# Performance work log

Hardware: AMD Instinct MI355X
Metric: run time of the kernel (lower is better)

## Reference

```python
import jax, jax.numpy as jnp
from jax import lax
import numpy as np

D_MODEL = 1024
BATCH = 8
SEQ = 2048
DEPTH = 2
DEC_BATCH = 128
DEC_SEQ = 1
PAST_LEN = 16384

N_EVEN = (DEPTH + 1) // 2
N_ODD = DEPTH // 2
CONV_CH = D_MODEL // 2
CONV_K = 31
DN_HEAD_DIM = 128
DN_HEADS = (D_MODEL // 2) // DN_HEAD_DIM
DN_WIDTH = DN_HEADS * DN_HEAD_DIM
QKV_CH = 3 * DN_WIDTH
SC_K = 4
DN_CHUNK = 64
EVEN_IN = 3 * CONV_CH + QKV_CH + DN_WIDTH + 2 * DN_HEADS
EVEN_MIX = CONV_CH + DN_WIDTH
EVEN_SPLITS = (CONV_CH, 2 * CONV_CH, 3 * CONV_CH, 3 * CONV_CH + QKV_CH,
               3 * CONV_CH + QKV_CH + DN_WIDTH, 3 * CONV_CH + QKV_CH + DN_WIDTH + DN_HEADS)
POOL_WINDOWS = (2, 4, 8, 16)
POOL_WIDTH = D_MODEL
POOL_GROUP = POOL_WIDTH // len(POOL_WINDOWS)
POOL_BUF = max(POOL_WINDOWS) - 1
N_MEM = 256
XA_HEADS = 4
XA_HEAD_DIM = D_MODEL // XA_HEADS
XA_WIDTH = XA_HEADS * XA_HEAD_DIM
EPS = 1e-6


def rms_norm(x, g):
    xf = x.astype(jnp.float32)
    y = xf * lax.rsqrt(jnp.mean(xf * xf, axis=-1, keepdims=True) + EPS)
    return y.astype(x.dtype) * g.astype(x.dtype)


def layer_norm(x, g, b):
    xf = x.astype(jnp.float32)
    xc = xf - jnp.mean(xf, axis=-1, keepdims=True)
    y = xc * lax.rsqrt(jnp.mean(xc * xc, axis=-1, keepdims=True) + EPS)
    return y.astype(x.dtype) * g.astype(x.dtype) + b.astype(x.dtype)


def l2_normalize(x):
    return x * lax.rsqrt(jnp.sum(x * x, axis=-1, keepdims=True) + EPS)


def causal_depthwise_conv(x, buf, w):
    k_len, ch = w.shape
    xp = jnp.concatenate([buf.astype(x.dtype), x], axis=1)
    y = lax.conv_general_dilated(xp, w.astype(x.dtype)[:, None, :], window_strides=(1,), padding='VALID',
                                 dimension_numbers=('NWC', 'WIO', 'NWC'), feature_group_count=ch)
    return y, xp[:, xp.shape[1] - (k_len - 1):]


def gated_delta_chunked(q, k, v, g, beta, s0):
    b, t, h, dk = q.shape
    dv = v.shape[-1]
    c = DN_CHUNK
    n = t // c

    def blocks(a):
        return jnp.moveaxis(a.reshape((b, n, c, h) + a.shape[3:]), 3, 1)

    q, k, v, g, beta = blocks(q * dk ** -0.5), blocks(k), blocks(v), blocks(g), blocks(beta)
    gc = jnp.cumsum(g, axis=-1)
    incl = jnp.tril(jnp.ones((c, c), dtype=bool))
    strict = jnp.tril(jnp.ones((c, c), dtype=bool), -1)
    diff = gc[..., :, None] - gc[..., None, :]
    decay = jnp.where(incl, jnp.exp(jnp.where(incl, diff, 0.0)), 0.0)
    kb = k * beta[..., None]
    a_low = jnp.where(strict, jnp.einsum('bhnid,bhnjd->bhnij', kb, k) * decay, 0.0)
    rhs = jnp.concatenate([v * beta[..., None], kb * jnp.exp(gc)[..., None]], axis=-1)
    sol = lax.linalg.triangular_solve(a_low + jnp.eye(c, dtype=a_low.dtype), rhs, left_side=True,
                                      lower=True, unit_diagonal=True)
    u, w = sol[..., :dv], sol[..., dv:]
    qk = jnp.where(incl, jnp.einsum('bhnid,bhnjd->bhnij', q, k) * decay, 0.0)
    q_dec = q * jnp.exp(gc)[..., None]
    k_dec = k * jnp.exp(gc[..., -1:] - gc)[..., None]
    g_last = jnp.exp(gc[..., -1])

    def step(s, xs):
        u_n, w_n, qd_n, kd_n, qk_n, gl_n = xs
        v_new = u_n - jnp.einsum('bhcd,bhde->bhce', w_n, s)
        o_n = jnp.einsum('bhcd,bhde->bhce', qd_n, s) + jnp.einsum('bhcj,bhje->bhce', qk_n, v_new)
        s = s * gl_n[..., None, None] + jnp.einsum('bhcd,bhce->bhde', kd_n, v_new)
        return s, o_n

    xs = tuple(jnp.moveaxis(a, 2, 0) for a in (u, w, q_dec, k_dec, qk, g_last))
    s_fin, o = lax.scan(step, s0, xs)
    o = jnp.transpose(o, (1, 0, 3, 2, 4)).reshape(b, t, h, dv)
    return o, s_fin


def gated_delta_recurrent(q, k, v, g, beta, s0):
    q = q * q.shape[-1] ** -0.5

    def step(s, xs):
        q_t, k_t, v_t, g_t, b_t = xs
        s = s * jnp.exp(g_t)[..., None, None]
        v_new = (v_t - jnp.einsum('bhd,bhde->bhe', k_t, s)) * b_t[..., None]
        s = s + jnp.einsum('bhd,bhe->bhde', k_t, v_new)
        return s, jnp.einsum('bhd,bhde->bhe', q_t, s)

    xs = tuple(jnp.moveaxis(a, 1, 0) for a in (q, k, v, g, beta))
    s_fin, o = lax.scan(step, s0, xs)
    return jnp.moveaxis(o, 0, 1), s_fin


def even_mixer(h, conv_buf, qkv_buf, s0, w_in, dw_w, dw_b, ln_g, ln_b, sc_w, a_log, dt_bias, dn_g, w_out,
               recurrent):
    b, t, _ = h.shape
    p = h @ w_in
    glu_val, glu_gate, gate_a, qkv, z, beta_l, a_l = jnp.split(p, EVEN_SPLITS, axis=-1)
    c, conv_buf_new = causal_depthwise_conv(glu_val * jax.nn.sigmoid(glu_gate), conv_buf, dw_w)
    c = jax.nn.silu(layer_norm(c + dw_b.astype(c.dtype), ln_g, ln_b))
    a_out = c * jax.nn.silu(gate_a)
    qkv_c, qkv_buf_new = causal_depthwise_conv(qkv, qkv_buf, sc_w)
    qkv_c = jax.nn.silu(qkv_c).astype(jnp.float32).reshape(b, t, 3, DN_HEADS, DN_HEAD_DIM)
    q = l2_normalize(qkv_c[:, :, 0])
    k = l2_normalize(qkv_c[:, :, 1])
    v = qkv_c[:, :, 2]
    beta = jax.nn.sigmoid(beta_l.astype(jnp.float32))
    g = -jnp.exp(a_log.astype(jnp.float32)) * jax.nn.softplus(a_l.astype(jnp.float32) + dt_bias.astype(jnp.float32))
    delta = gated_delta_recurrent if recurrent else gated_delta_chunked
    o, s_new = delta(q, k, v, g, beta, s0.astype(jnp.float32))
    o = rms_norm(o, dn_g) * jax.nn.silu(z.astype(jnp.float32).reshape(b, t, DN_HEADS, DN_HEAD_DIM))
    b_out = o.reshape(b, t, DN_WIDTH).astype(h.dtype)
    y = jnp.concatenate([a_out, b_out], axis=-1) @ w_out
    return y, conv_buf_new, qkv_buf_new, s_new.astype(s0.dtype)


def causal_multiscale_pool(u, buf, start_pos):
    b, t, ch = u.shape
    up = jnp.concatenate([buf.astype(u.dtype), u], axis=1)
    cs = jnp.cumsum(up.astype(jnp.float32), axis=1)
    cs = jnp.concatenate([jnp.zeros((b, 1, ch), jnp.float32), cs], axis=1)
    pos = start_pos + jnp.arange(t)
    end = cs[:, POOL_BUF + 1:POOL_BUF + 1 + t]
    means = []
    for gi, win in enumerate(POOL_WINDOWS):
        sl = slice(gi * POOL_GROUP, (gi + 1) * POOL_GROUP)
        begin = cs[:, POOL_BUF + 1 - win:POOL_BUF + 1 - win + t, sl]
        cnt = jnp.minimum(pos + 1, win).astype(jnp.float32)
        means.append((end[..., sl] - begin) / cnt[None, :, None])
    pooled = jnp.concatenate(means, axis=-1) - u.astype(jnp.float32)
    return pooled.astype(u.dtype), up[:, up.shape[1] - POOL_BUF:]


def odd_mixer(h, pool_buf, w_in, w_pool, b_pool, scale, w_out, start_pos):
    b, t, _ = h.shape
    u, gate = jnp.split(h @ w_in, 2, axis=-1)
    pooled, buf_new = causal_multiscale_pool(u, pool_buf, start_pos)
    z = jnp.einsum('btgc,gcd->btgd', pooled.reshape(b, t, len(POOL_WINDOWS), POOL_GROUP), w_pool) + b_pool
    z = z.reshape(b, t, POOL_WIDTH) * scale * jax.nn.silu(gate)
    return z @ w_out, buf_new


def memory_cross_attention(h, mk, mv, wq, wo):
    b, t, _ = h.shape
    q = (h @ wq).reshape(b, t, XA_HEADS, XA_HEAD_DIM)
    s = jnp.einsum('bthd,bmhd->bhtm', q, mk.astype(q.dtype)).astype(jnp.float32) * XA_HEAD_DIM ** -0.5
    pr = jax.nn.softmax(s, axis=-1).astype(q.dtype)
    o = jnp.einsum('bhtm,bmhd->bthd', pr, mv.astype(q.dtype)).reshape(b, t, XA_WIDTH)
    return o @ wo


def trunk(x, conv_bufs, qkv_bufs, dn_states, pool_bufs, mem_k, mem_v, prm, start_pos, recurrent):
    new_conv, new_qkv, new_dn, new_pool = [], [], [], []
    for l in range(DEPTH):
        h = rms_norm(x, prm['norm_mix'][l])
        if l % 2 == 0:
            e = l // 2
            y, cb, qb, st = even_mixer(h, conv_bufs[e], qkv_bufs[e], dn_states[e], prm['w_in_even'][e],
                                       prm['dw_w'][e], prm['dw_b'][e], prm['ln_a_g'][e], prm['ln_a_b'][e],
                                       prm['sc_w'][e], prm['a_log'][e], prm['dt_bias'][e],
                                       prm['dn_norm_g'][e], prm['w_out_even'][e], recurrent)
            new_conv.append(cb)
            new_qkv.append(qb)
            new_dn.append(st)
        else:
            o = l // 2
            y, pb = odd_mixer(h, pool_bufs[o], prm['w_in_odd'][o], prm['w_pool'][o], prm['b_pool'][o],
                              prm['pool_scale'][o], prm['w_out_odd'][o], start_pos)
            new_pool.append(pb)
        x = x + y
        h = rms_norm(x, prm['norm_xattn'][l])
        x = x + memory_cross_attention(h, mem_k[l], mem_v[l], prm['w_xq'][l], prm['w_xo'][l])
    y = rms_norm(x, prm['norm_final'])
    return y, jnp.stack(new_conv), jnp.stack(new_qkv), jnp.stack(new_dn), jnp.stack(new_pool)


def setup_inputs(seed: int = 0) -> dict:
    key = jax.random.key(seed)
    ks = jax.random.split(key, 40)

    def nrm(k, shape, scale):
        return jax.random.normal(k, shape, jnp.float32) * scale

    dt = jnp.exp(jax.random.uniform(ks[20], (N_EVEN, DN_HEADS), jnp.float32, np.log(1e-3), np.log(1e-1)))
    return {
        'x_prompt': nrm(ks[0], (BATCH, SEQ, D_MODEL), 1.0),
        'x_sample': nrm(ks[1], (DEC_BATCH, DEC_SEQ, D_MODEL), 1.0),
        'state_conv_a': nrm(ks[2], (N_EVEN, DEC_BATCH, CONV_K - 1, CONV_CH), 0.5),
        'state_qkv_conv': nrm(ks[3], (N_EVEN, DEC_BATCH, SC_K - 1, QKV_CH), 1.0),
        'state_delta': nrm(ks[4], (N_EVEN, DEC_BATCH, DN_HEADS, DN_HEAD_DIM, DN_HEAD_DIM), 0.1),
        'state_pool': nrm(ks[5], (N_ODD, DEC_BATCH, POOL_BUF, POOL_WIDTH), 1.0),
        'cache_mem_k': nrm(ks[6], (DEPTH, DEC_BATCH, N_MEM, XA_HEADS, XA_HEAD_DIM), 1.0),
        'cache_mem_v': nrm(ks[7], (DEPTH, DEC_BATCH, N_MEM, XA_HEADS, XA_HEAD_DIM), 1.0),
        'mem_prompt': nrm(ks[8], (BATCH, N_MEM, D_MODEL), 1.0),
        'norm_mix': 1.0 + nrm(ks[9], (DEPTH, D_MODEL), 0.02),
# ... rest of the reference not shown
```

## Files before the change

### kernel.hip

```cpp
#include <hip/hip_runtime.h>
#include <hip/hip_cooperative_groups.h>
#include <cstdio>
namespace cg = cooperative_groups;

#define DI __device__ __forceinline__
typedef unsigned short bfr;
using bf16x8 = __attribute__((ext_vector_type(8))) short;
using f32x16 = __attribute__((ext_vector_type(16))) float;
typedef __bf16 bf2_t __attribute__((ext_vector_type(2)));
typedef float fl2_t __attribute__((ext_vector_type(2)));
typedef unsigned u32x4 __attribute__((ext_vector_type(4)));
#define MFMA32(a, b, c) __builtin_amdgcn_mfma_f32_32x32x16_bf16((a), (b), (c), 0, 0, 0)

constexpr int NROW = 16512;
constexpr int NPR = 16384;
constexpr int DM = 1024;
constexpr int EIN = 3592, EINP = 3584;
constexpr float EPSF = 1e-6f;

constexpr size_t O_Y = 0;
constexpr size_t O_CONVP = 16777216 + 131072;
constexpr size_t O_QKVP = O_CONVP + 122880;
constexpr size_t O_DELTAP = O_QKVP + 36864;
constexpr size_t O_POOLP = O_DELTAP + 524288;
// ... 272 lines not shown
  const int t = tt - 32;
  if (tt < 928) {
    int kt = tt / 58, nt = tt % 58;
    transpose_tile(p.w_in_even, EIN, p.WtInE, 3712, kt * 64, nt * 64, sm, EIN);
  } else if (t < 1152) {
    int u = t - 896;
    transpose_tile(p.w_out_even, 1024, p.WtOutE, 1024, (u >> 4) * 64, (u & 15) * 64, sm);
  } else if (t < 1664) {
    int u = t - 1152;
    transpose_tile(p.w_in_odd, 2048, p.WtInO, 2048, (u >> 5) * 64, (u & 31) * 64, sm);
  } else if (t < 1728) {
    int u = t - 1664, g = u >> 4, v = u & 15;
    transpose_tile(p.w_pool + (size_t)g * 65536, 256, p.WtPool + (size_t)g * 65536, 256, (v >> 2) * 64, (v & 3) * 64, sm);
  } else if (t < 1984) {
    int u = t - 1728;
    transpose_tile(p.w_out_odd, 1024, p.WtOutO, 1024, (u >> 4) * 64, (u & 15) * 64, sm);
  } else {
    int u = t - 1984, m = u >> 8, v = u & 255;
    int which = m >> 1, l = m & 1;
    const float* src = (which == 0 ? p.w_xq : which == 1 ? p.w_xk : which == 2 ? p.w_xv : p.w_xo) + (size_t)l * 1048576;
    bfr* dst = (which == 0 ? p.WtXq : which == 1 ? p.WtXk : which == 2 ? p.WtXv : p.WtXo) + (size_t)l * 1048576;
    transpose_tile(src, 1024, dst, 1024, (v >> 4) * 64, (v & 15) * 64, sm);
  }
}
DI int transpose_early(int i) { return i < 928 ? i : (2016 + 512) + (i - 928); }
DI int transpose_late(int i) { return i < 1600 ? 928 + i : (2016 + 1536) + (i - 1600); }

DI void phase_prep(const Params& p, char* smem) {
  float* sm = (float*)smem;
  for (int i = blockIdx.x; i < 1952; i += gridDim.x) transpose_item(p, transpose_early(i), sm);
  {
    for (int i = blockIdx.x * 256 + threadIdx.x; i < 4 * NROW; i += gridDim.x * 256) p.SS[i] = 0.f;
    const int n4 = 2048 * 1024 / 4;
    for (int i = blockIdx.x * 256 + threadIdx.x; i < n4; i += gridDim.x * 256) {
      float4 v = ((const float4*)p.mem_prompt)[i];
      uint2 o;
      o.x = pack2(v.x, v.y);
      o.y = pack2(v.z, v.w);
      ((uint2*)p.MPB)[i] = o;
    }
  }
  {
    const int lane = threadIdx.x & 63, wid = threadIdx.x >> 6;
    float* wT = (float*)smem;
    for (int i = opaque_tid(); i < 2048; i += 256) {
      const int k = i >> 1, hf = i & 1;
      float4 w = *(const float4*)(p.w_in_even + (size_t)k * EIN + EINP + hf * 4);
      wT[(hf * 4 + 0) * 1024 + k] = w.x; wT[(hf * 4 + 1) * 1024 + k] = w.y;
      wT[(hf * 4 + 2) * 1024 + k] = w.z; wT[(hf * 4 + 3) * 1024 + k] = w.w;
    }
    __syncthreads();
    for (int row = blockIdx.x * 4 + wid; row < NROW; row += gridDim.x * 4) {
      const float* xr = row < NPR ? p.x_prompt + (size_t)row * DM : p.x_sample + (size_t)(row - NPR) * DM;
      float4 v[4];
      float ss = 0.f;
#pragma unroll
      for (int j = 0; j < 4; ++j) {
        v[j] = ((const float4*)xr)[j * 64 + lane];
        ss += v[j].x * v[j].x + v[j].y * v[j].y + v[j].z * v[j].z + v[j].w * v[j].w;
      }
      ss = wave_sum(ss);
      float inv = rsqrtf(ss * (1.0f / 1024.0f) + EPSF);
      float part[8];
#pragma unroll
      for (int c = 0; c < 8; ++c) part[c] = 0.f;
#pragma unroll
      for (int j = 0; j < 4; ++j) {
        float4 g = ((const float4*)p.norm_mix)[j * 64 + lane];
        uint2 o;
        const float h0 = v[j].x * inv * g.x, h1 = v[j].y * inv * g.y, h2 = v[j].z * inv * g.z, h3 = v[j].w * inv * g.w;
        o.x = pack2(h0, h1);
        o.y = pack2(h2, h3);
        ((uint2*)(p.H + (size_t)row * DM))[j * 64 + lane] = o;
#pragma unroll
        for (int c = 0; c < 8; ++c) {
          float4 w = ((const float4*)(wT + c * 1024))[j * 64 + lane];
          part[c] += h0 * w.x + h1 * w.y + h2 * w.z + h3 * w.w;
        }
      }
#pragma unroll
      for (int c = 0; c < 8; ++c) part[c] = wave_sum(part[c]);
      if (lane == 0) {
        float4 a = {part[0], part[1], part[2], part[3]}, b = {part[4], part[5], part[6], part[7]};
        ((float4*)(p.BGR + (size_t)row * 8))[0] = a;
        ((float4*)(p.BGR + (size_t)row * 8))[1] = b;
      }
    }
    __syncthreads();
  }
}

DI void phase_rmsnorm(const Params& p, const float* g) {
  const int lane = threadIdx.x & 63, wid = threadIdx.x >> 6;
  for (int row = blockIdx.x * 4 + wid; row < NROW; row += gridDim.x * 4) {
    const float* xr = p.X + (size_t)row * DM;
    float4 v[4];
    float ss = 0.f;
#pragma unroll
    for (int j = 0; j < 4; ++j) {
      v[j] = ((const float4*)xr)[j * 64 + lane];
      ss += v[j].x * v[j].x + v[j].y * v[j].y + v[j].z * v[j].z + v[j].w * v[j].w;
    }
    ss = wave_sum(ss);
    float inv = rsqrtf(ss * (1.0f / 1024.0f) + EPSF);
#pragma unroll
    for (int j = 0; j < 4; ++j) {
      float4 gg = ((const float4*)g)[j * 64 + lane];
      uint2 o;
      o.x = pack2(v[j].x * inv * gg.x, v[j].y * inv * gg.y);
      o.y = pack2(v[j].z * inv * gg.z, v[j].w * inv * gg.w);
      ((uint2*)(p.H + (size_t)row * DM))[j * 64 + lane] = o;
    }
  }
}

DI void phase_final_norm(const Params& p) {
  const float* ss = p.SS + 3 * NROW;
  for (int i = blockIdx.x * 256 + threadIdx.x; i < NROW * 256; i += gridDim.x * 256) {
    const int row = i >> 8, c4 = i & 255;
    float4 v = ((const float4*)p.X)[i];
    float4 g = ((const float4*)p.norm_final)[c4];
    const float inv = rsqrtf(ss[row] * (1.0f / 1024.0f) + EPSF);
    float4 o = {v.x * inv * g.x, v.y * inv * g.y, v.z * inv * g.z, v.w * inv * g.w};
    ((float4*)(p.out + O_Y))[i] = o;
  }
}

DI void phase_gemm_in_even(const Params& p, char* smem) {
  const int NT1 = 128 * 14, NT2 = 4 * 64;
  {
    bfr* PB = p.PB;
    gemm_sample<false>(p.H, 1024, p.WtInE, 3712, 1024, EINP, smem,
                       [=](int row, int col, float v) -> float { PB[(size_t)row * EINP + col] = f2bf(v); return 0.f; },
                       [=](int, float) {});
  }
  for (int t = blockIdx.x; t < NT1 + NT2; t += gridDim.x) {
    if (t < NT1) {
      int mt = t / 14, nt = t % 14;
      bfr* PB = p.PB;
      gemm_tile<1024>(p.H, p.WtInE, 3712, 1024, mt * 128, nt * 256, smem,
                [=](int row, int col, float v) { PB[(size_t)row * EINP + col] = f2bf(v); });
    } else {
      int u = t - NT1, gsel = u >> 6, v = u & 63, mt = v >> 2, nt = v & 3;
      int isv = gsel >> 1, l = gsel & 1;
      if (!isv) {
        float* o = p.out + O_MEMK + (size_t)l * 2097152;
        bfr* kb = p.KB + (size_t)l * 2097152;
        gemm_tile<1024>(p.MPB, p.WtXk + (size_t)l * 1048576, 1024, 1024, mt * 128, nt * 256, smem,
                  [=](int row, int col, float v) {
                    o[(size_t)row * 1024 + col] = v;
                    kb[(size_t)row * 1024 + col] = f2bf(v);
                  });
      } else {
        float* o = p.out + O_MEMV + (size_t)l * 2097152;
        bfr* vt = p.VT + (size_t)l * 2097152;
        gemm_tile<1024>(p.MPB, p.WtXv + (size_t)l * 1048576, 1024, 1024, mt * 128, nt * 256, smem,
                  [=](int row, int col, float v) {
                    o[(size_t)row * 1024 + col] = v;
                    const int ml = row & 15;
                    const int rowpart = (row >> 8) * 262144 + ((row & 255) >> 4) * 512 + ((ml >> 2) & 1) * 256 + (((ml >> 3) << 2) | (ml & 3));
                    const int colpart = (col >> 8) * 65536 + ((col & 255) >> 5) * 8192 + (col & 31) * 8;
                    vt[rowpart + colpart] = f2bf(v);
                  });
      }
    }
  }
}

template <bool IS_P, bool EDGE>
DI void qkv_token(const Params& p, int row, int lane) {
  const int t = row & 2047, b = row >> 11, s = row - NPR;
#pragma unroll 6
  for (int grp = 0; grp < 12; ++grp) {
    const int ch = grp * 128 + lane * 2;
    float x0[4], x1[4];
    if (IS_P) {
      unsigned u[4];
#pragma unroll
      for (int j = 0; j < 4; ++j) {
        const int rc = (!EDGE || t - 3 + j >= 0) ? (row - 3 + j) : row;
        u[j] = *(const unsigned*)(p.PB + (size_t)rc * EINP + 1536 + ch);
      }
#pragma unroll
      for (int j = 0; j < 4; ++j) {
        const bool ok = (!EDGE || t - 3 + j >= 0);
        x0[j] = ok ? bflo(u[j]) : 0.f;
        x1[j] = ok ? bfhi(u[j]) : 0.f;
      }
    } else {
#pragma unroll
      for (int j = 0; j < 3; ++j) {
        float2 f = *(const float2*)(p.state_qkv_conv + ((size_t)s * 3 + j) * 1536 + ch);
        x0[j] = f.x; x1[j] = f.y;
      }
      unsigned u = *(const unsigned*)(p.PB + (size_t)row * EINP + 1536 + ch);
      x0[3] = bflo(u); x1[3] = bfhi(u);
    }
    float a0 = 0.f, a1 = 0.f;
#pragma unroll
    for (int j = 0; j < 4; ++j) {
      float2 w = *(const float2*)(p.sc_w + (size_t)j * 1536 + ch);
      a0 += w.x * x0[j]; a1 += w.y * x1[j];
    }
    float y0 = siluf_(a0), y1 = siluf_(a1);
    if (grp < 8) {
      float ss = wave_sum(y0 * y0 + y1 * y1);
      float inv = rsqrtf(ss + EPSF);
      if (grp < 4) inv *= 0.08838834764831845f;
      y0 *= inv; y1 *= inv;
    }
    float2 o = {y0, y1};
    *(float2*)(p.QKV + (size_t)row * 1536 + ch) = o;
    if (IS_P) {
      if (t >= 2045) {
        float2 c = {x0[3], x1[3]};
        *(float2*)(p.out + O_QKVP + ((size_t)b * 3 + (t - 2045)) * 1536 + ch) = c;
      }
    } else {
      float2 c0 = {x0[1], x1[1]}, c1 = {x0[2], x1[2]}, c2 = {x0[3], x1[3]};
      *(float2*)(p.out + O_QKVS + ((size_t)s * 3 + 0) * 1536 + ch) = c0;
      *(float2*)(p.out + O_QKVS + ((size_t)s * 3 + 1) * 1536 + ch) = c1;
      *(float2*)(p.out + O_QKVS + ((size_t)s * 3 + 2) * 1536 + ch) = c2;
    }
  }
  if (lane < 4) {
    float bl = p.BGR[(size_t)row * 8 + lane], al = p.BGR[(size_t)row * 8 + 4 + lane];
    float beta = sigmoidf_(bl);
    float xx = al + p.dt_bias[lane];
    float sp = xx > 20.f ? xx : log1pf(__expf(xx));
    float g = -__expf(p.a_log[lane]) * sp;
    p.BG[(size_t)row * 8 + lane] = beta;
    p.BG[(size_t)row * 8 + 4 + lane] = g;
  }
}

template <int G0>
DI void qkv_run4_half(const Params& p, int row0, int lane) {
  const int t0 = row0 & 2047, b = row0 >> 11;
  unsigned u[4][7];
  float2 w[4][4];
#pragma unroll
  for (int i = 0; i < 7; ++i) {
    const int rr = (i >= 3 || t0 > 0) ? (row0 - 3 + i) : row0;
    const bfr* rp = p.PB + (size_t)rr * EINP + 1536 + G0 * 128 + lane * 2;
#pragma unroll
    for (int g = 0; g < 4; ++g) u[g][i] = *(const unsigned*)(rp + g * 128);
  }
#pragma unroll
  for (int j = 0; j < 4; ++j) {
    const float* wp = p.sc_w + (size_t)j * 1536 + G0 * 128 + lane * 2;
#pragma unroll
    for (int g = 0; g < 4; ++g) w[g][j] = *(const float2*)(wp + g * 128);
  }
  const float hm = (t0 > 0) ? 1.f : 0.f;
#pragma unroll
  for (int k = 0; k < 4; ++k) {
    const int row = row0 + k;
#pragma unroll
    for (int g = 0; g < 4; ++g) {
      const int grp = G0 + g;
      const int ch = grp * 128 + lane * 2;
      float a0 = 0.f, a1 = 0.f;
#pragma unroll
      for (int j = 0; j < 4; ++j) {
        const int i = k + j;
        const float m = (i >= 3) ? 1.f : hm;
        a0 += w[g][j].x * (bflo(u[g][i]) * m);
        a1 += w[g][j].y * (bfhi(u[g][i]) * m);
      }
      float y0 = siluf_(a0), y1 = siluf_(a1);
      if (grp < 8) {
        float ss = wave_sum(y0 * y0 + y1 * y1);
        float inv = rsqrtf(ss + EPSF);
        if (grp < 4) inv *= 0.08838834764831845f;
        y0 *= inv; y1 *= inv;
      }
      float2 o = {y0, y1};
      *(float2*)(p.QKV + (size_t)row * 1536 + ch) = o;
      if (t0 == 2044 && k >= 1) {
        float2 c = {bflo(u[g][k + 3]), bfhi(u[g][k + 3])};
        *(float2*)(p.out + O_QKVP + ((size_t)b * 3 + (k - 1)) * 1536 + ch) = c;
      }
    }
  }
}
DI void qkv_run4(const Params& p, int row0, int lane) {
  qkv_run4_half<0>(p, row0, lane);
  qkv_run4_half<4>(p, row0, lane);
  qkv_run4_half<8>(p, row0, lane);
  if (lane < 16) {
    const int row = row0 + (lane >> 2), hd = lane & 3;
    float bl = p.BGR[(size_t)row * 8 + hd], al = p.BGR[(size_t)row * 8 + 4 + hd];
    float beta = sigmoidf_(bl);
    float xx = al + p.dt_bias[hd];
    float sp = xx > 20.f ? xx : log1pf(__expf(xx));
    float g = -__expf(p.a_log[hd]) * sp;
    p.BG[(size_t)row * 8 + hd] = beta;
    p.BG[(size_t)row * 8 + 4 + hd] = g;
  }
}

DI void conv_a_prompt_item(const Params& p, int item, float* sm) {
  const int half = item & 1, tile = (item >> 1) & 63, b = item >> 7;
  const int tid = threadIdx.x, c = half * 256 + tid, t0 = tile * 32;
  {
    const int tg = tid >> 5, c8 = tid & 31;
    u32x4 vv[8], gg[8];
#pragma unroll
    for (int ps = 0; ps < 8; ++ps) {
      const int i = tg + 8 * ps;
      const int tt = t0 - 30 + i;
      const size_t row = (size_t)b * 2048 + ((tt >= 0 && i < 62) ? tt : t0);
      vv[ps] = *(const u32x4*)(p.PB + row * EINP + half * 256 + c8 * 8);
      gg[ps] = *(const u32x4*)(p.PB + row * EINP + 512 + half * 256 + c8 * 8);
    }
#pragma unroll
    for (int ps = 0; ps < 8; ++ps) {
      const int i = tg + 8 * ps;
      const int tt = t0 - 30 + i;
      const float msk = (tt >= 0) ? 1.f : 0.f;
      float o8[8];
#pragma unroll
      for (int e = 0; e < 4; ++e) {
        o8[2 * e] = bflo(vv[ps][e]) * sigmoidf_(bflo(gg[ps][e])) * msk;
        o8[2 * e + 1] = bfhi(vv[ps][e]) * sigmoidf_(bfhi(gg[ps][e])) * msk;
      }
      if (i < 62) {
        float4 a0 = {o8[0], o8[1], o8[2], o8[3]}, a1 = {o8[4], o8[5], o8[6], o8[7]};
        *(float4*)(sm + i * 256 + c8 * 8) = a0;
        *(float4*)(sm + i * 256 + c8 * 8 + 4) = a1;
      }
    }
    __syncthreads();
  }
  float w[31];
#pragma unroll
  for (int j = 0; j < 31; ++j) w[j] = p.dw_w[j * 512 + c];
  const float bias = p.dw_b[c];
#pragma unroll 1
  for (int o = 0; o < 32; ++o) {
    float acc = bias;
#pragma unroll
    for (int j = 0; j < 31; ++j) acc += w[j] * sm[(o + j) * 256 + tid];
    p.CONV[((size_t)b * 2048 + t0 + o) * 512 + c] = acc;
  }
  if (tile == 63) {
#pragma unroll 1
    for (int j = 0; j < 30; ++j) p.out[O_CONVP + ((size_t)b * 30 + j) * 512 + c] = sm[(32 + j) * 256 + tid];
  }
  __syncthreads();
}

DI void conv_a_sample_item(const Params& p, int s) {
  const int tid = threadIdx.x;
  const size_t row = NPR + s;
#pragma unroll
  for (int cc = 0; cc < 2; ++cc) {
    int c = tid + cc * 256;
    float val = bf2f(p.PB[row * EINP + c]);
    float gate = bf2f(p.PB[row * EINP + 512 + c]);
    float gl = val * sigmoidf_(gate);
    float acc = p.dw_b[c] + p.dw_w[30 * 512 + c] * gl;
#pragma unroll 6
    for (int j = 0; j < 30; ++j) {
      float st = p.state_conv_a[((size_t)s * 30 + j) * 512 + c];
      acc += p.dw_w[j * 512 + c] * st;
      if (j >= 1) p.out[O_CONVS + ((size_t)s * 30 + j - 1) * 512 + c] = st;
    }
    p.out[O_CONVS + ((size_t)s * 30 + 29) * 512 + c] = gl;
    p.CONV[row * 512 + c] = acc;
  }
}

DI void phase_even_pw_conv(const Params& p, char* smem) {
  for (int it = blockIdx.x; it < 1024 + 128; it += gridDim.x) {
    if (it < 1024) conv_a_prompt_item(p, it, (float*)smem);
    else conv_a_sample_item(p, it - 1024);
  }
}
DI void phase_even_pw_qkv(const Params& p) {
  const int lane = threadIdx.x & 63, wid = threadIdx.x >> 6;
  for (int run = blockIdx.x * 4 + wid; run < NPR / 4; run += gridDim.x * 4) qkv_run4(p, run * 4, lane);
  for (int row = NPR + blockIdx.x * 4 + wid; row < NROW; row += gridDim.x * 4) qkv_token<false, false>(p, row, lane);
}
DI void phase_even_pointwise(const Params& p, char* smem) {
  phase_even_pw_conv(p, smem);
  phase_even_pw_qkv(p);
}

DI void chunk_prep(const Params& p, int item, char* smem) {
  const int tid = threadIdx.x, lane = tid & 63, wid = tid >> 6, r = lane & 31, hl = lane >> 5;
  const int n = item & 31, hh = (item >> 5) & 3, b = item >> 7;
  const size_t row0 = (size_t)b * 2048 + n * 64;
  float* gcs = (float*)smem;
  float* betas = gcs + 64;
  float* egs = betas + 64;
  float* kscale = egs + 64;
  bfr* qs = (bfr*)(smem + 1024);
  bfr* ks_ = qs + 64 * 136;
  float* Am = (float*)(smem + 1024 + 2 * 64 * 136 * 2);
  bfr* wsb = qs;
  if (tid < 64) {
    float beta = p.BG[(row0 + tid) * 8 + hh];
    float g = p.BG[(row0 + tid) * 8 + 4 + hh];
    float v = g;
#pragma unroll
    for (int off = 1; off < 64; off <<= 1) {
      float t = __shfl_up(v, off);
      if (lane >= off) v += t;
    }
    float gl = __shfl(v, 63);
    gcs[tid] = v;
    betas[tid] = beta;
    egs[tid] = __expf(v);
    kscale[tid] = __expf(gl - v);
    if (tid == 63) p.GL[item] = __expf(gl);
  }
#pragma unroll
  for (int i = 0; i < 8; ++i) {
    int idx = tid + i * 256, row = idx >> 5, c4 = idx & 31;
    float4 q = *(const float4*)(p.QKV + (row0 + row) * 1536 + hh * 128 + c4 * 4);
    float4 k = *(const float4*)(p.QKV + (row0 + row) * 1536 + 512 + hh * 128 + c4 * 4);
    uint2 qo, ko;
    qo.x = pack2(q.x, q.y); qo.y = pack2(q.z, q.w);
    ko.x = pack2(k.x, k.y); ko.y = pack2(k.z, k.w);
    *(uint2*)(qs + row * 136 + c4 * 4) = qo;
    *(uint2*)(ks_ + row * 136 + c4 * 4) = ko;
  }
  __syncthreads();
  {
    const int mi = wid >> 1, ni = wid & 1;
    f32x16 akk, aqk;
#pragma unroll
    for (int q = 0; q < 16; ++q) { akk[q] = 0.f; aqk[q] = 0.f; }
#pragma unroll
    for (int ks = 0; ks < 8; ++ks) {
      bf16x8 ka = *(const bf16x8*)(ks_ + (mi * 32 + r) * 136 + ks * 16 + hl * 8);
      bf16x8 qa = *(const bf16x8*)(qs + (mi * 32 + r) * 136 + ks * 16 + hl * 8);
      bf16x8 kb = *(const bf16x8*)(ks_ + (ni * 32 + r) * 136 + ks * 16 + hl * 8);
      akk = MFMA32(ka, kb, akk);
      aqk = MFMA32(qa, kb, aqk);
    }
    bfr* qkf = (bfr*)(p.QKF + (size_t)item * 512);
#pragma unroll
    for (int q = 0; q < 16; ++q) {
      int i = mi * 32 + crow(q, hl), j = ni * 32 + r;
      float dec = (i >= j) ? __expf(gcs[i] - gcs[j]) : 0.f;
      Am[i * 68 + j] = (i > j) ? akk[q] * betas[i] * dec : 0.f;
      float qv = (i >= j) ? aqk[q] * dec : 0.f;
      int ksj = j >> 4, jl = j & 15, h2 = (jl >> 2) & 1, jj = ((jl >> 3) << 2) | (jl & 3);
      qkf[((mi * 4 + ksj) * 64 + h2 * 32 + (i & 31)) * 8 + jj] = f2bf(qv);
    }
  }
  {
    uint4* QD = p.QD + (size_t)item * 1024;
#pragma unroll
    for (int i = 0; i < 4; ++i) {
      int idx = tid + i * 256, f = idx >> 6, ln = idx & 63, mt = f >> 3, ks = f & 7, m = ln & 31, h2 = ln >> 5;
      int ri = mt * 32 + m, d0 = ks * 16 + h2 * 4;
      float sc = egs[ri];
      const float* src = p.QKV + (row0 + ri) * 1536 + hh * 128 + d0;
      float4 a = *(const float4*)src, c = *(const float4*)(src + 8);
      uint4 o;
      o.x = pack2(a.x * sc, a.y * sc); o.y = pack2(a.z * sc, a.w * sc);
      o.z = pack2(c.x * sc, c.y * sc); o.w = pack2(c.z * sc, c.w * sc);
      QD[f * 64 + ln] = o;
    }
    uint4* KD = p.KD + (size_t)item * 1024;
#pragma unroll
    for (int i = 0; i < 4; ++i) {
      int idx = tid + i * 256, f = idx >> 6, ln = idx & 63, mt = f >> 2, ks = f & 3, m = ln & 31, h2 = ln >> 5;
      int d = mt * 32 + m;
      float vals[8];
#pragma unroll
      for (int j = 0; j < 8; ++j) {
        int c = ks * 16 + 8 * (j >> 2) + 4 * h2 + (j & 3);
        vals[j] = p.QKV[(row0 + c) * 1536 + 512 + hh * 128 + d] * kscale[c];
      }
      uint4 o;
      o.x = pack2(vals[0], vals[1]); o.y = pack2(vals[2], vals[3]);
      o.z = pack2(vals[4], vals[5]); o.w = pack2(vals[6], vals[7]);
      KD[f * 64 + ln] = o;
    }
  }
  __syncthreads();
  {
    const int c = tid;
    const float* src = (c < 128) ? (p.QKV + row0 * 1536 + 1024 + hh * 128 + c) : (p.QKV + row0 * 1536 + 512 + hh * 128 + (c - 128));
    float sol[64];
#pragma unroll
    for (int i = 0; i < 64; ++i) {
      float rhs = src[(size_t)i * 1536] * betas[i];
      if (c >= 128) rhs *= egs[i];
      float acc = rhs, acc1 = 0.f;
#pragma unroll
      for (int j = 0; j < i; ++j) {
        if (j & 1) acc1 -= Am[i * 68 + j] * sol[j];
        else acc -= Am[i * 68 + j] * sol[j];
      }
      sol[i] = acc + acc1;
    }
    if (c < 128) {
      float* U = p.U + (size_t)item * 8192;
#pragma unroll
      for (int i = 0; i < 64; ++i) U[i * 128 + c] = sol[i];
    } else {
#pragma unroll
      for (int i = 0; i < 64; ++i) wsb[i * 136 + (c - 128)] = f2bf(-sol[i]);
    }
  }
  __syncthreads();
  {
    uint4* WN = p.WN + (size_t)item * 1024;
#pragma unroll
    for (int i = 0; i < 4; ++i) {
      int idx = tid + i * 256, f = idx >> 6, ln = idx & 63, mt = f >> 3, ks = f & 7, m = ln & 31, h2 = ln >> 5;
      int ri = mt * 32 + m, d0 = ks * 16 + h2 * 4;
      uint2 a = *(const uint2*)(wsb + ri * 136 + d0), c = *(const uint2*)(wsb + ri * 136 + d0 + 8);
      uint4 o = {a.x, a.y, c.x, c.y};
      WN[f * 64 + ln] = o;
    }
  }
  __syncthreads();
}

DI void branch_a_final_row(const Params& p, int row, int lane) {
  const float* cr = p.CONV + (size_t)row * 512;
  float4 v[2];
  float s = 0.f;
#pragma unroll
  for (int j = 0; j < 2; ++j) {
    v[j] = ((const float4*)cr)[j * 64 + lane];
    s += v[j].x + v[j].y + v[j].z + v[j].w;
  }
  float mean = wave_sum(s) * (1.0f / 512.0f);
  float vs = 0.f;
#pragma unroll
  for (int j = 0; j < 2; ++j) {
    v[j].x -= mean; v[j].y -= mean; v[j].z -= mean; v[j].w -= mean;
    vs += v[j].x * v[j].x + v[j].y * v[j].y + v[j].z * v[j].z + v[j].w * v[j].w;
  }
  float inv = rsqrtf(wave_sum(vs) * (1.0f / 512.0f) + EPSF);
#pragma unroll
  for (int j = 0; j < 2; ++j) {
    int c = (j * 64 + lane) * 4;
    float4 g = *(const float4*)(p.ln_a_g + c), bb = *(const float4*)(p.ln_a_b + c);
    uint2 gu = *(const uint2*)(p.PB + (size_t)row * EINP + 1024 + c);
    float y0 = siluf_(v[j].x * inv * g.x + bb.x) * siluf_(bflo(gu.x));
    float y1 = siluf_(v[j].y * inv * g.y + bb.y) * siluf_(bfhi(gu.x));
    float y2 = siluf_(v[j].z * inv * g.z + bb.z) * siluf_(bflo(gu.y));
    float y3 = siluf_(v[j].w * inv * g.w + bb.w) * siluf_(bfhi(gu.y));
    uint2 o;
    o.x = pack2(y0, y1); o.y = pack2(y2, y3);
    *(uint2*)(p.MIX + (size_t)row * 1024 + c) = o;
  }
}

DI void delta_sample_item(const Params& p, int item, char* smem) {
  const int s = item >> 2, hh = item & 3, tid = threadIdx.x;
  const size_t row = NPR + s;
  float* ksm = (float*)smem;
  float* qsm = ksm + 128;
  float* part = qsm + 128;
  if (tid < 128) ksm[tid] = p.QKV[row * 1536 + 512 + hh * 128 + tid];
  else qsm[tid - 128] = p.QKV[row * 1536 + hh * 128 + (tid - 128)];
  const float beta = p.BG[row * 8 + hh], a = __expf(p.BG[row * 8 + 4 + hh]);
  __syncthreads();
  const int e = tid & 127, half = tid >> 7, d0 = half * 64;
  const float* S0 = p.state_delta + (((size_t)s * 4 + hh) * 128 + d0) * 128 + e;
  float* So = p.out + O_DELTAS + (((size_t)s * 4 + hh) * 128 + d0) * 128 + e;
  float Sr[64];
  float ksum = 0.f;
#pragma unroll
  for (int i = 0; i < 64; ++i) {
    Sr[i] = S0[(size_t)i * 128] * a;
    ksum += ksm[d0 + i] * Sr[i];
  }
  part[half * 128 + e] = ksum;
  __syncthreads();
  const float kS = part[e] + part[128 + e];
  const float v = p.QKV[row * 1536 + 1024 + hh * 128 + e];
  const float vnew = (v - kS) * beta;
  float oo = 0.f;
#pragma unroll
  for (int i = 0; i < 64; ++i) {
    Sr[i] += ksm[d0 + i] * vnew;
    So[(size_t)i * 128] = Sr[i];
    oo += qsm[d0 + i] * Sr[i];
  }
  __syncthreads();
  part[half * 128 + e] = oo;
  __syncthreads();
  if (half == 0) p.ODN[row * 512 + hh * 128 + e] = part[e] + part[128 + e];
  __syncthreads();
}

DI void phase_chunk_prep(const Params& p, char* smem) {
  for (int it = blockIdx.x; it < 1024; it += gridDim.x) chunk_prep(p, it, smem);
}

DI void scan_item(const Params& p, int item, char* smem) {
  const int tid = threadIdx.x, lane = tid & 63, es = tid >> 6, r = lane & 31, hl = lane >> 5;
  const int b = item >> 2, hh = item & 3;
  u32x4* bufA = (u32x4*)smem;
  u32x4* bufB = (u32x4*)(smem + 32768);
  const u32x4* gWN = (const u32x4*)p.WN + (size_t)item * 32 * 1024;
  const u32x4* gQD = (const u32x4*)p.QD + (size_t)item * 32 * 1024;
  const u32x4* gKD = (const u32x4*)p.KD + (size_t)item * 32 * 1024;
  const u32x4* gQK = (const u32x4*)p.QKF + (size_t)item * 32 * 512;
  const float* gU = p.U + (size_t)item * 32 * 8192;
  const int uo = hl * 4 * 128 + es * 32 + r;
  const int oo = hl * 4 * 512 + es * 32 + r;
#define GLDS(gp, lp) __builtin_amdgcn_global_load_lds((const unsigned*)(gp), (unsigned*)(lp), 16, 0, 0)
  f32x16 S[4];
#pragma unroll
  for (int d = 0; d < 4; ++d)
#pragma unroll
    for (int q = 0; q < 16; ++q) S[d][q] = 0.f;
  f32x16 vn[2], o[2], op[2];
#pragma unroll
  for (int i = 0; i < 4; ++i) {
    GLDS(gWN + tid + i * 256, bufA + tid + i * 256);
    GLDS(gQD + tid + i * 256, bufA + 1024 + tid + i * 256);
  }
#pragma unroll
  for (int ct = 0; ct < 2; ++ct)
#pragma unroll
    for (int q = 0; q < 16; ++q) vn[ct][q] = gU[(ct * 32 + crow(q, 0)) * 128 + uo];
  asm volatile("s_waitcnt vmcnt(0)" ::: "memory");
  __syncthreads();
#pragma unroll 1
  for (int n = 0; n < 32; ++n) {
    const int chunk = item * 32 + n;
    const float gl = p.GL[chunk];
    const int n1 = (n + 1 < 32) ? n + 1 : 31;
    if (n > 0) {
      float* odp = p.ODN + ((size_t)b * 2048 + (n - 1) * 64) * 512 + hh * 128;
#pragma unroll
      for (int ct = 0; ct < 2; ++ct)
#pragma unroll
        for (int q = 0; q < 16; ++q) odp[(ct * 32 + crow(q, 0)) * 512 + oo] = op[ct][q];
    }
    {
      const u32x4* k0 = gQK + n * 512;
      const u32x4* d0 = gKD + n * 1024;
#pragma unroll
      for (int i = 0; i < 2; ++i) GLDS(k0 + tid + i * 256, bufB + tid + i * 256);
#pragma unroll
      for (int i = 0; i < 4; ++i) GLDS(d0 + tid + i * 256, bufB + 512 + tid + i * 256);
    }
    {
      bf16x8 Sb[4][2];
#pragma unroll
      for (int d = 0; d < 4; ++d) { Sb[d][0] = pack8(S[d], 0); Sb[d][1] = pack8(S[d], 1); }
#pragma unroll
      for (int ct = 0; ct < 2; ++ct)
#pragma unroll
        for (int q = 0; q < 16; ++q) o[ct][q] = 0.f;
#pragma unroll
      for (int ct = 0; ct < 2; ++ct)
#pragma unroll
        for (int ks = 0; ks < 8; ++ks) {
          bf16x8 aw = __builtin_bit_cast(bf16x8, bufA[(ct * 8 + ks) * 64 + lane]);
          bf16x8 aq = __builtin_bit_cast(bf16x8, bufA[1024 + (ct * 8 + ks) * 64 + lane]);
          vn[ct] = MFMA32(aw, Sb[ks >> 1][ks & 1], vn[ct]);
          o[ct] = MFMA32(aq, Sb[ks >> 1][ks & 1], o[ct]);
        }
    }
    bf16x8 Vb[2][2];
#pragma unroll
    for (int ct = 0; ct < 2; ++ct) { Vb[ct][0] = pack8(vn[ct], 0); Vb[ct][1] = pack8(vn[ct], 1); }
    asm volatile("s_waitcnt vmcnt(0)" ::: "memory");
    __syncthreads();
    {
      const u32x4* w1 = gWN + n1 * 1024;
      const u32x4* q1 = gQD + n1 * 1024;
#pragma unroll
      for (int i = 0; i < 4; ++i) {
        GLDS(w1 + tid + i * 256, bufA + tid + i * 256);
        GLDS(q1 + tid + i * 256, bufA + 1024 + tid + i * 256);
      }
      const float* u1 = gU + n1 * 8192;
#pragma unroll
      for (int ct = 0; ct < 2; ++ct)
#pragma unroll
        for (int q = 0; q < 16; ++q) vn[ct][q] = u1[(ct * 32 + crow(q, 0)) * 128 + uo];
    }
#pragma unroll
    for (int ct = 0; ct < 2; ++ct)
#pragma unroll
      for (int ks = 0; ks < 4; ++ks) {
        bf16x8 a = __builtin_bit_cast(bf16x8, bufB[(ct * 4 + ks) * 64 + lane]);
        o[ct] = MFMA32(a, Vb[ks >> 1][ks & 1], o[ct]);
      }
#pragma unroll
    for (int d = 0; d < 4; ++d) {
#pragma unroll
      for (int q = 0; q < 16; ++q) S[d][q] *= gl;
#pragma unroll
      for (int ks = 0; ks < 4; ++ks) {
        bf16x8 a = __builtin_bit_cast(bf16x8, bufB[512 + (d * 4 + ks) * 64 + lane]);
        S[d] = MFMA32(a, Vb[ks >> 1][ks & 1], S[d]);
      }
    }
#pragma unroll
    for (int ct = 0; ct < 2; ++ct) op[ct] = o[ct];
    asm volatile("s_waitcnt vmcnt(0)" ::: "memory");
    __syncthreads();
  }
  {
    float* odp = p.ODN + ((size_t)b * 2048 + 31 * 64) * 512 + hh * 128;
#pragma unroll
    for (int ct = 0; ct < 2; ++ct)
#pragma unroll
      for (int q = 0; q < 16; ++q) odp[(ct * 32 + crow(q, 0)) * 512 + oo] = op[ct][q];
  }
#undef GLDS
  float* so = p.out + O_DELTAP + ((size_t)(b * 4 + hh) * 128) * 128;
#pragma unroll
  for (int d = 0; d < 4; ++d)
#pragma unroll
    for (int q = 0; q < 16; ++q) so[(d * 32 + crow(q, 0)) * 128 + uo] = S[d][q];
  __syncthreads();
}

DI void phase_scan(const Params& p, char* smem) {
  const int lane = threadIdx.x & 63, wid = threadIdx.x >> 6;
  if (gridDim.x >= 64) {
    if (blockIdx.x < 32) {
      scan_item(p, blockIdx.x, smem);
    } else {
      const int nb = gridDim.x - 32, bi = blockIdx.x - 32;
      for (int it = bi; it < 512; it += nb) delta_sample_item(p, it, smem);
      for (int row = bi * 4 + wid; row < NROW; row += nb * 4) branch_a_final_row(p, row, lane);
      __syncthreads();
      for (int i = bi; i < 2112; i += nb) transpose_item(p, transpose_late(i), (float*)smem);
    }
  } else {
    for (int it = blockIdx.x; it < 32; it += gridDim.x) scan_item(p, it, smem);
    for (int it = blockIdx.x; it < 512; it += gridDim.x) delta_sample_item(p, it, smem);
    for (int row = blockIdx.x * 4 + wid; row < NROW; row += gridDim.x * 4) branch_a_final_row(p, row, lane);
    __syncthreads();
    for (int i = blockIdx.x; i < 2112; i += gridDim.x) transpose_item(p, transpose_late(i), (float*)smem);
  }
}

DI void phase_delta_post(const Params& p) {
  const int lane = threadIdx.x & 63, wid = threadIdx.x >> 6;
  const int stride = gridDim.x * 4;
  const float2 g = *(const float2*)(p.dn_norm_g + lane * 2);
  for (int row = blockIdx.x * 4 + wid; row < NROW; row += 2 * stride) {
    const int r1 = row + stride;
    const bool has1 = r1 < NROW;
    const int rows[2] = {row, has1 ? r1 : row};
    float2 o[2][4];
    unsigned zu[2][4];
#pragma unroll
    for (int k = 0; k < 2; ++k)
#pragma unroll
      for (int hh = 0; hh < 4; ++hh) {
        const int ch = hh * 128 + lane * 2;
        o[k][hh] = *(const float2*)(p.ODN + (size_t)rows[k] * 512 + ch);
        zu[k][hh] = *(const unsigned*)(p.PB + (size_t)rows[k] * EINP + 3072 + ch);
      }
#pragma unroll
    for (int k = 0; k < 2; ++k)
#pragma unroll
      for (int hh = 0; hh < 4; ++hh) {
        const int ch = hh * 128 + lane * 2;
        float ss = wave_sum(o[k][hh].x * o[k][hh].x + o[k][hh].y * o[k][hh].y);
        float inv = rsqrtf(ss * (1.0f / 128.0f) + EPSF);
        float y0 = o[k][hh].x * inv * g.x * siluf_(bflo(zu[k][hh]));
        float y1 = o[k][hh].y * inv * g.y * siluf_(bfhi(zu[k][hh]));
        if (k == 0 || has1) *(unsigned*)(p.MIX + (size_t)rows[k] * 1024 + 512 + ch) = pack2(y0, y1);
      }
  }
}

template <bool FIRST, bool HAS_H>
DI void phase_gemm_resid(const Params& p, const bfr* A, const bfr* Wt, const float* gnext, float* ss, char* smem) {
  float* X = p.X;
  bfr* Hn = p.H;
  {
    const float* xs = p.x_sample - (size_t)NPR * 1024;
    gemm_sample<true>(A, 1024, Wt, 1024, 1024, 1024, smem,
                      [=](int row, int col, float v) -> float {
                        const size_t o = (size_t)row * 1024 + col;
                        const float xn = (FIRST ? xs[o] : X[o]) + v;
                        X[o] = xn;
                        if (HAS_H) Hn[o] = f2bf(xn * gnext[col]);
                        return xn;
                      },
                      [=](int row, float s2) { unsafeAtomicAdd(ss + row, s2); });
  }
  for (int t = blockIdx.x; t < 128 * 4; t += gridDim.x) {
    const int mt = t >> 2, nt = t & 3, m0 = mt * 128, n0 = nt * 256;
    f32x16 acc[2][4];
    gemm_mainloop<1024>(A, Wt, 1024, 1024, m0, n0, smem, acc);
    int tid2 = threadIdx.x;
    asm volatile("" : "+v"(tid2));
    const int lane = tid2 & 63, wid = tid2 >> 6, wr = wid >> 1, wc = wid & 1, r = lane & 31, hl = lane >> 5;
    const float* xsrc = FIRST ? p.x_prompt : X;
    const int rbase = m0 + wr * 64 + 4 * hl, cbase = n0 + wc * 128 + r;
#pragma unroll
    for (int i = 0; i < 2; ++i) {
#pragma unroll
      for (int qh = 0; qh < 2; ++qh) {
        float rs[8];
#pragma unroll
        for (int q = 0; q < 8; ++q) rs[q] = 0.f;
#pragma unroll
        for (int jh = 0; jh < 2; ++jh) {
          float xo[2][8];
#pragma unroll
          for (int jj = 0; jj < 2; ++jj)
#pragma unroll
            for (int q = 0; q < 8; ++q)
              xo[jj][q] = xsrc[(rbase + i * 32 + crow(qh * 8 + q, 0)) * 1024 + cbase + (jh * 2 + jj) * 32];
#pragma unroll
          for (int q = 0; q < 8; ++q) {
            const int o = (rbase + i * 32 + crow(qh * 8 + q, 0)) * 1024 + cbase;
#pragma unroll
            for (int jj = 0; jj < 2; ++jj) {
              const int j = jh * 2 + jj;
              const float xn = xo[jj][q] + acc[i][j][qh * 8 + q];
              X[o + j * 32] = xn;
              if (HAS_H) Hn[o + j * 32] = f2bf(xn * gnext[cbase + j * 32]);
              rs[q] += xn * xn;
            }
          }
        }
#pragma unroll
        for (int q = 0; q < 8; ++q) rs[q] = half32_sum_hi(rs[q]);
        if (r == 31) {
#pragma unroll
          for (int q = 0; q < 8; ++q) unsafeAtomicAdd(ss + rbase + i * 32 + crow(qh * 8 + q, 0), rs[q]);
        }
      }
    }
  }
}
DI void phase_gemm_bf16out(const Params& p, const bfr* A, const bfr* Wt, bfr* C, int N, const float* ss, char* smem) {
  const int ntn = N >> 8;
  gemm_sample<false>(A, 1024, Wt, N, 1024, N, smem,
                     [=](int row, int col, float v) -> float {
                       float inv = rsqrtf(ss[row] * (1.0f / 1024.0f) + EPSF);
                       C[(size_t)row * N + col] = f2bf(v * inv);
                       return 0.f;
                     },
                     [=](int, float) {});
  for (int t = blockIdx.x; t < 128 * ntn; t += gridDim.x) {
    int mt = t / ntn, nt = t % ntn;
    gemm_tile<1024>(A, Wt, N, 1024, mt * 128, nt * 256, smem,
              [=](int row, int col, float v) {
                float inv = rsqrtf(ss[row] * (1.0f / 1024.0f) + EPSF);
                C[(size_t)row * N + col] = f2bf(v * inv);
              });
  }
}

DI void attn_prompt_wave(const Params& p, int l, int b, int hh, int tt, bfr* Obuf) {
  const int lane = threadIdx.x & 63, r = lane & 31, hl = lane >> 5;
  const size_t row0 = (size_t)b * 2048 + tt * 32;
  const bfr* Qp = p.ACT2 + (row0 + r) * 1024 + hh * 256 + hl * 8;
  const bfr* Kp = p.KB + (size_t)l * 2097152 + ((size_t)b * 256 + r) * 1024 + hh * 256 + hl * 8;
  f32x16 st[8];
#pragma unroll
  for (int m = 0; m < 8; ++m)
#pragma unroll
    for (int q = 0; q < 16; ++q) st[m][q] = 0.f;
#pragma unroll 2
  for (int ks = 0; ks < 16; ++ks) {
    bf16x8 qf = *(const bf16x8*)(Qp + ks * 16);
#pragma unroll
    for (int m = 0; m < 8; ++m) {
      bf16x8 kf = *(const bf16x8*)(Kp + (size_t)m * 32 * 1024 + ks * 16);
      st[m] = MFMA32(kf, qf, st[m]);
    }
  }
  float mx = -3.0e38f;
#pragma unroll
  for (int m = 0; m < 8; ++m)
#pragma unroll
    for (int q = 0; q < 16; ++q) mx = fmaxf(mx, st[m][q]);
  mx = fmaxf(mx, __shfl_xor(mx, 32));
  float sum = 0.f;
#pragma unroll
  for (int m = 0; m < 8; ++m)
#pragma unroll
    for (int q = 0; q < 16; ++q) {
      float e = __expf((st[m][q] - mx) * 0.0625f);
      st[m][q] = e;
      sum += e;
    }
  sum += __shfl_xor(sum, 32);
  const float inv = 1.0f / sum;
  bf16x8 pb[8][2];
#pragma unroll
  for (int m = 0; m < 8; ++m) { pb[m][0] = pack8(st[m], 0); pb[m][1] = pack8(st[m], 1); }
  const uint4* VT = (const uint4*)(p.VT + (size_t)l * 2097152) + ((size_t)(b * 4 + hh) * 8) * 16 * 64 + lane;
  bfr* Op = Obuf + (row0 + r) * 1024 + hh * 256;
#pragma unroll 1
  for (int half = 0; half < 2; ++half) {
    f32x16 o[4];
#pragma unroll
    for (int d = 0; d < 4; ++d)
#pragma unroll
      for (int q = 0; q < 16; ++q) o[d][q] = 0.f;
#pragma unroll
    for (int ks = 0; ks < 16; ++ks) {
#pragma unroll
      for (int d = 0; d < 4; ++d) {
        bf16x8 vf = ldfrag(VT + ((size_t)(half * 4 + d) * 16 + ks) * 64);
        o[d] = MFMA32(vf, pb[ks >> 1][ks & 1], o[d]);
      }
    }
#pragma unroll
    for (int d = 0; d < 4; ++d)
#pragma unroll
      for (int g4 = 0; g4 < 4; ++g4) {
        int dim = (half * 4 + d) * 32 + 8 * g4 + 4 * hl;
        uint2 ov;
        ov.x = pack2(o[d][g4 * 4 + 0] * inv, o[d][g4 * 4 + 1] * inv);
        ov.y = pack2(o[d][g4 * 4 + 2] * inv, o[d][g4 * 4 + 3] * inv);
        *(uint2*)(Op + dim) = ov;
      }
  }
}

DI void attn_prompt_block(const Params& p, int l, int b, int hh, int tt4, char* smem, bfr* Obuf) {
  int tid = threadIdx.x;
  asm volatile("" : "+v"(tid));
  const int lane = tid & 63, wid = tid >> 6, r = lane & 31, hl = lane >> 5;
  const int row0 = b * 2048 + (tt4 * 4 + wid) * 32;
  const int qoff = (row0 + r) * 1024 + hh * 256 + hl * 8;
  const bfr* Kg = p.KB + (size_t)l * 2097152 + (size_t)(b * 256) * 1024 + hh * 256;
  const u32x4* VTg = (const u32x4*)(p.VT + (size_t)l * 2097152) + (size_t)((b * 4 + hh) * 8) * 16 * 64;
  bfr* kbuf = (bfr*)smem;
  u32x4* vbuf = (u32x4*)smem;
  u32x4 sr[8];
#define LOADK(c_) do { _Pragma("unroll") for (int i = 0; i < 4; ++i) { const int ch = tid + i * 256; \
    sr[i] = *(const u32x4*)(Kg + (ch >> 2) * 1024 + (c_) * 32 + (ch & 3) * 8); } } while (0)
#define STOREK() do { _Pragma("unroll") for (int i = 0; i < 4; ++i) { const int ch = tid + i * 256; \
    *(u32x4*)(kbuf + (ch >> 2) * 40 + (ch & 3) * 8) = sr[i]; } } while (0)
#define LOADV(v_, tid) do { _Pragma("unroll") for (int i = 0; i < 8; ++i) { const int idx = tid + i * 256, f = idx >> 6; \
    sr[i] = VTg[(((v_) >> 1) * 4 + (f >> 3)) * 1024 + (((v_) & 1) * 8 + (f & 7)) * 64 + (idx & 63)]; } } while (0)
#define STOREV(tid) do { _Pragma("unroll") for (int i = 0; i < 8; ++i) vbuf[tid + i * 256] = sr[i]; } while (0)
  f32x16 st[8];
#pragma unroll
  for (int m = 0; m < 8; ++m)
#pragma unroll
    for (int q = 0; q < 16; ++q) st[m][q] = 0.f;
  LOADK(0);
  STOREK();
  __syncthreads();
#pragma unroll
  for (int c = 0; c < 8; ++c) {
    if (c < 7) LOADK(c + 1); else LOADV(0, tid);
    bf16x8 qf[2];
#pragma unroll
    for (int ksl = 0; ksl < 2; ++ksl) qf[ksl] = *(const bf16x8*)(p.ACT2 + qoff + (c * 2 + ksl) * 16);
#pragma unroll
    for (int ksl = 0; ksl < 2; ++ksl)
#pragma unroll
      for (int m = 0; m < 8; ++m) {
        bf16x8 kf = *(const bf16x8*)(kbuf + (m * 32 + r) * 40 + ksl * 16 + hl * 8);
        st[m] = MFMA32(kf, qf[ksl], st[m]);
      }
    __syncthreads();
    if (c < 7) STOREK(); else STOREV(tid);
    __syncthreads();
  }
  float mx = -3.0e38f;
#pragma unroll
  for (int m = 0; m < 8; ++m)
#pragma unroll
    for (int q = 0; q < 16; ++q) mx = fmaxf(mx, st[m][q]);
  mx = fmaxf(mx, __shfl_xor(mx, 32));
  float sum = 0.f;
#pragma unroll
  for (int m = 0; m < 8; ++m)
#pragma unroll
    for (int q = 0; q < 16; ++q) {
      float e = __expf((st[m][q] - mx) * 0.0625f);
      st[m][q] = e;
      sum += e;
    }
  sum += __shfl_xor(sum, 32);
  const float inv = 1.0f / sum;
  bf16x8 pb[8][2];
#pragma unroll
  for (int m = 0; m < 8; ++m) { pb[m][0] = pack8(st[m], 0); pb[m][1] = pack8(st[m], 1); }
  int tidv = threadIdx.x;
  asm volatile("" : "+v"(tidv));
  const int lanev = tidv & 63, rv = lanev & 31, hlv = lanev >> 5;
  const int ooff = (b * 2048 + (tt4 * 4 + (tidv >> 6)) * 32 + rv) * 1024 + hh * 256;
  f32x16 o[4];
#pragma unroll
  for (int v = 0; v < 4; ++v) {
    if (v < 3) LOADV(v + 1, tidv);
    if ((v & 1) == 0) {
#pragma unroll
      for (int d = 0; d < 4; ++d)
#pragma unroll
        for (int q = 0; q < 16; ++q) o[d][q] = 0.f;
    }
#pragma unroll
    for (int kk = 0; kk < 8; ++kk)
#pragma unroll
      for (int d = 0; d < 4; ++d) {
        bf16x8 vf = __builtin_bit_cast(bf16x8, vbuf[(d * 8 + kk) * 64 + lanev]);
        o[d] = MFMA32(vf, pb[((v & 1) * 8 + kk) >> 1][kk & 1], o[d]);
        if (d == 3) __builtin_amdgcn_sched_barrier(0);
      }
    if (v & 1) {
#pragma unroll
      for (int d = 0; d < 4; ++d)
#pragma unroll
        for (int g4 = 0; g4 < 4; ++g4) {
          int dim = ((v >> 1) * 4 + d) * 32 + 8 * g4 + 4 * hlv;
          uint2 ov;
          ov.x = pack2(o[d][g4 * 4 + 0] * inv, o[d][g4 * 4 + 1] * inv);
          ov.y = pack2(o[d][g4 * 4 + 2] * inv, o[d][g4 * 4 + 3] * inv);
          *(uint2*)(Obuf + ooff + dim) = ov;
        }
    }
    __syncthreads();
    if (v < 3) { STOREV(tidv); __syncthreads(); }
  }
#undef LOADK
#undef STOREK
#undef LOADV
#undef STOREV
}

DI void attn_sample_item(const Params& p, int l, int item, char* smem, bfr* Obuf) {
  const int s = item >> 2, hh = item & 3, tid = threadIdx.x, lane = tid & 63, wid = tid >> 6;
  float* qsm = (float*)smem;
  float* sc = qsm + 256;
  float* red = sc + 256;
  const size_t row = NPR + s;
  qsm[tid] = bf2f(p.ACT2[row * 1024 + hh * 256 + tid]);
  __syncthreads();
  const int grp = lane >> 4, l16 = lane & 15;
  float4 q4[4];
// ... 248 lines not shown
```

Baseline: 1.511 ms.

## Move branch-A conv work into scan phase alongside delta scan blocks

```diff
diff --git a/kernel.hip b/kernel.hip
--- a/kernel.hip
+++ b/kernel.hip
@@ -598,7 +598,9 @@
 
 DI void conv_a_prompt_item(const Params& p, int item, float* sm) {
   const int half = item & 1, tile = (item >> 1) & 63, b = item >> 7;
-  const int tid = threadIdx.x, c = half * 256 + tid, t0 = tile * 32;
+  int tid = threadIdx.x;
+  asm volatile("" : "+v"(tid));
+  const int c = half * 256 + tid, t0 = tile * 32;
   {
     const int tg = tid >> 5, c8 = tid & 31;
     u32x4 vv[8], gg[8];
@@ -680,7 +682,6 @@
   for (int row = NPR + blockIdx.x * 4 + wid; row < NROW; row += gridDim.x * 4) qkv_token<false, false>(p, row, lane);
 }
 DI void phase_even_pointwise(const Params& p, char* smem) {
-  phase_even_pw_conv(p, smem);
   phase_even_pw_qkv(p);
 }
 
@@ -1020,6 +1021,24 @@
   __syncthreads();
 }
 
+DI void branch_a_unit(const Params& p, int u, char* smem) {
+  int tidu = threadIdx.x;
+  asm volatile("" : "+v"(tidu));
+  const int lane = tidu & 63, wid = tidu >> 6;
+  if (u < 512) {
+    conv_a_prompt_item(p, u * 2, (float*)smem);
+    conv_a_prompt_item(p, u * 2 + 1, (float*)smem);
+    __syncthreads();
+    const int row0 = (u >> 6) * 2048 + (u & 63) * 32;
+    for (int k = wid; k < 32; k += 4) branch_a_final_row(p, row0 + k, lane);
+  } else {
+    conv_a_sample_item(p, u - 512);
+    __syncthreads();
+    if (wid == 0) branch_a_final_row(p, NPR + (u - 512), lane);
+  }
+  __syncthreads();
+}
+
 DI void phase_scan(const Params& p, char* smem) {
   const int lane = threadIdx.x & 63, wid = threadIdx.x >> 6;
   if (gridDim.x >= 64) {
@@ -1027,16 +1046,16 @@
       scan_item(p, blockIdx.x, smem);
     } else {
       const int nb = gridDim.x - 32, bi = blockIdx.x - 32;
-      for (int it = bi; it < 512; it += nb) delta_sample_item(p, it, smem);
-      for (int row = bi * 4 + wid; row < NROW; row += nb * 4) branch_a_final_row(p, row, lane);
-      __syncthreads();
-      for (int i = bi; i < 2112; i += nb) transpose_item(p, transpose_late(i), (float*)smem);
+      for (int w = bi; w < 640 + 512 + 2112; w += nb) {
+        if (w < 640) branch_a_unit(p, w, smem);
+        else if (w < 1152) delta_sample_item(p, w - 640, smem);
+        else transpose_item(p, transpose_late(w - 1152), (float*)smem);
+      }
     }
   } else {
     for (int it = blockIdx.x; it < 32; it += gridDim.x) scan_item(p, it, smem);
     for (int it = blockIdx.x; it < 512; it += gridDim.x) delta_sample_item(p, it, smem);
-    for (int row = blockIdx.x * 4 + wid; row < NROW; row += gridDim.x * 4) branch_a_final_row(p, row, lane);
-    __syncthreads();
+    for (int u = blockIdx.x; u < 640; u += gridDim.x) branch_a_unit(p, u, smem);
     for (int i = blockIdx.x; i < 2112; i += gridDim.x) transpose_item(p, transpose_late(i), (float*)smem);
   }
 }
```

After: 1.464 ms. 3.1% less time.
